# Kernel tuning notes

Hardware: AMD Instinct MI355X
Metric: run time of the kernel (lower is better)

## Reference

```python
"""Hybrid autoregressive decoder trunk with parallel head groups (Hymba-style integration).

Each of DEPTH layers computes
  (shift1, scale1, gate1, shift2, scale2, gate2) = W_ada silu(c) + b_ada
  h = RMSNorm(x) * (1 + scale1) + shift1
  [q | f | i | g | u] = h W_in                      (one combined input projection)
  y_A = HGRN2(q, f, i, g)    (8 heads, state 128x128 per head, causal chunkwise recurrence)
  y_B = MultiScalePool(u)    (4 channel groups, trailing mean windows 2/4/8/16 minus identity)
  x = x + gate1 * ([y_A || y_B] W_out)               (one output projection)
  h = RMSNorm(x) * (1 + scale2) + shift2
  x = x + gate2 * ConvGLU(h)  (up-proj, causal depthwise conv width 3 on gate branch, silu gate, down-proj)
and a final RMSNorm.
Inputs: x (BATCH, SEQ, D_MODEL), c (BATCH, D_MODEL), per-layer weights stacked on a leading DEPTH axis.
Output: (BATCH, SEQ, D_MODEL).
"""
import jax
import jax.numpy as jnp
from jax import lax

D_MODEL = 2048
BATCH = 4
SEQ = 4096
DEPTH = 4

D_HGRN = D_MODEL // 2
HGRN_HEAD_DIM = 128
HGRN_HEADS = D_HGRN // HGRN_HEAD_DIM
D_POOL = D_MODEL - D_HGRN
POOL_WINDOWS = (2, 4, 8, 16)
POOL_GROUPS = len(POOL_WINDOWS)
POOL_GROUP_DIM = D_POOL // POOL_GROUPS
D_MIX = D_HGRN + D_POOL
D_IN = 4 * D_HGRN + D_POOL
D_FF = ((8 * D_MODEL // 3 + 255) // 256) * 256
CONV_WIDTH = 3
CHUNK = 64
N_MOD = 6
EPS = 1e-6


def rms_norm(x, gain):
    xf = x.astype(jnp.float32)
    y = xf * lax.rsqrt(jnp.mean(xf * xf, axis=-1, keepdims=True) + EPS)
    return (y * gain.astype(jnp.float32)).astype(x.dtype)


def hgrn2_chunked(q, k, v, log_f):
    B, S, H, Dk = q.shape
    Dv = v.shape[-1]
    n = S // CHUNK

    def to_chunks(t):
        return t.reshape(B, n, CHUNK, H, t.shape[-1]).transpose(1, 0, 3, 2, 4)

    qc, kc, vc, gc = (to_chunks(t) for t in (q, k, v, log_f))
    causal = jnp.tril(jnp.ones((CHUNK, CHUNK), dtype=bool))[:, :, None]

    def step(state, inp):
        qn, kn, vn, gn = inp
        b = jnp.cumsum(gn, axis=-2)
        diff = b[:, :, :, None, :] - b[:, :, None, :, :]
        decay = jnp.where(causal, jnp.exp(jnp.where(causal, diff, 0.0)), 0.0)
        scores = jnp.einsum('bhtd,bhsd,bhtsd->bhts', qn, kn, decay)
        o = (jnp.einsum('bhts,bhsv->bhtv', scores, vn)
             + jnp.einsum('bhtd,bhdv->bhtv', qn * jnp.exp(b), state))
        b_last = b[:, :, -1:, :]
        state = (jnp.exp(b_last[:, :, 0, :, None]) * state
                 + jnp.einsum('bhsd,bhsv->bhdv', kn * jnp.exp(b_last - b), vn))
        return state, o

    s0 = jnp.zeros((B, H, Dk, Dv), jnp.float32)
    _, o = lax.scan(step, s0, (qc, kc, vc, gc))
    return o.transpose(1, 0, 3, 2, 4).reshape(B, S, H, Dv)


def hgrn2_branch(q, f, i, g, lb, norm_g):
    B, S, _ = q.shape

    def heads(t):
        return t.astype(jnp.float32).reshape(B, S, HGRN_HEADS, HGRN_HEAD_DIM)

    qh = heads(jax.nn.silu(q)) * (HGRN_HEAD_DIM ** -0.5)
    z = heads(f)
    lbh = lb.astype(jnp.float32).reshape(HGRN_HEADS, HGRN_HEAD_DIM)
    log_f = jax.nn.log_sigmoid(z) + jnp.log1p(lbh * jnp.exp(-z))
    kh = (1.0 - lbh) * jax.nn.sigmoid(-z)
    o = hgrn2_chunked(qh, kh, heads(i), log_f)
    o = rms_norm(o, norm_g).reshape(B, S, D_HGRN)
    return (o * jax.nn.silu(g.astype(jnp.float32))).astype(q.dtype)


def pool_branch(u, pool_w, pool_scale):
    B, S, _ = u.shape
    uf = u.astype(jnp.float32).reshape(B, S, POOL_GROUPS, POOL_GROUP_DIM)
    cs = jnp.pad(jnp.cumsum(uf, axis=1), ((0, 0), (1, 0), (0, 0), (0, 0)))
    counts_base = jnp.arange(1, S + 1, dtype=jnp.float32)
    means = []
    for gi, w in enumerate(POOL_WINDOWS):
        csg = cs[:, :, gi]
        prev = jnp.pad(csg, ((0, 0), (w - 1, 0), (0, 0)))[:, :S]
        count = jnp.minimum(counts_base, float(w))
        means.append((csg[:, 1:] - prev) / count[None, :, None])
    pooled = jnp.stack(means, axis=2) - uf
    y = jnp.einsum('bsgd,gde->bsge', pooled, pool_w.astype(jnp.float32)).reshape(B, S, D_POOL)
    return (y * pool_scale.astype(jnp.float32)).astype(u.dtype)


def conv_glu(h, w_up, conv_w, conv_b, w_down):
    a, v = jnp.split(h @ w_up, 2, axis=-1)
    S = a.shape[1]
    ap = jnp.pad(a, ((0, 0), (CONV_WIDTH - 1, 0), (0, 0)))
    conv = conv_b
    for tap in range(CONV_WIDTH):
        conv = conv + conv_w[tap] * ap[:, tap:tap + S]
    return (jax.nn.silu(conv) * v) @ w_down


def setup_inputs(seed: int = 0):
    key = jax.random.key(seed)
    ks = jax.random.split(key, 17)
    f32 = jnp.float32

    def nrm(k, shape, scale):
        return jax.random.normal(k, shape, f32) * scale

    def gain(k, shape):
        return 1.0 + 0.02 * jax.random.normal(k, shape, f32)

    return {
        'x': nrm(ks[0], (BATCH, SEQ, D_MODEL), 1.0),
        'c': nrm(ks[1], (BATCH, D_MODEL), 1.0),
        'ada_w': nrm(ks[2], (DEPTH, D_MODEL, N_MOD * D_MODEL), 0.5 * D_MODEL ** -0.5),
        'ada_b': nrm(ks[3], (DEPTH, N_MOD * D_MODEL), 0.01),
        'mix_norm_g': gain(ks[4], (DEPTH, D_MODEL)),
        'w_in': nrm(ks[5], (DEPTH, D_MODEL, D_IN), D_MODEL ** -0.5),
        'hgrn_lower_bounds': nrm(ks[6], (DEPTH, D_HGRN), 0.1),
        'hgrn_norm_g': gain(ks[7], (DEPTH, HGRN_HEAD_DIM)),
        'pool_w': nrm(ks[8], (DEPTH, POOL_GROUPS, POOL_GROUP_DIM, POOL_GROUP_DIM), POOL_GROUP_DIM ** -0.5),
        'pool_scale': gain(ks[9], (DEPTH, D_POOL)),
        'w_out': nrm(ks[10], (DEPTH, D_MIX, D_MODEL), D_MIX ** -0.5),
        'ffn_norm_g': gain(ks[11], (DEPTH, D_MODEL)),
        'w_up': nrm(ks[12], (DEPTH, D_MODEL, 2 * D_FF), D_MODEL ** -0.5),
        'conv_w': nrm(ks[13], (DEPTH, CONV_WIDTH, D_FF), CONV_WIDTH ** -0.5),
        'conv_b': nrm(ks[14], (DEPTH, D_FF), 0.01),
        'w_down': nrm(ks[15], (DEPTH, D_FF, D_MODEL), D_FF ** -0.5),
        'final_norm_g': gain(ks[16], (D_MODEL,)),
    }


def reference(x, c, ada_w, ada_b, mix_norm_g, w_in, hgrn_lower_bounds, hgrn_norm_g, pool_w,
              pool_scale, w_out, ffn_norm_g, w_up, conv_w, conv_b, w_down, final_norm_g):
    p = jax.nn.softmax(hgrn_lower_bounds.astype(jnp.float32), axis=0)
    lower_bounds = jnp.clip(jnp.cumsum(p, axis=0) - p[0:1], 0.0, 1.0)
    c_act = jax.nn.silu(c)
    for l in range(DEPTH):
        mod = (c_act @ ada_w[l] + ada_b[l])[:, None, :]
        shift1, scale1, gate1, shift2, scale2, gate2 = jnp.split(mod, N_MOD, axis=-1)

        h = rms_norm(x, mix_norm_g[l]) * (1.0 + scale1) + shift1
        proj = h @ w_in[l]
        q, f, i, g, u = jnp.split(proj, [D_HGRN, 2 * D_HGRN, 3 * D_HGRN, 4 * D_HGRN], axis=-1)
        y_a = hgrn2_branch(q, f, i, g, lower_bounds[l], hgrn_norm_g[l])
        y_b = pool_branch(u, pool_w[l], pool_scale[l])
        x = x + gate1 * (jnp.concatenate([y_a, y_b], axis=-1) @ w_out[l])

        h = rms_norm(x, ffn_norm_g[l]) * (1.0 + scale2) + shift2
        x = x + gate2 * conv_glu(h, w_up[l], conv_w[l], conv_b[l], w_down[l])
    return rms_norm(x, final_norm_g)
```

## Files before the change

kernel.hip:

```cpp
#include <hip/hip_runtime.h>
#include <stdint.h>
#include <stdio.h>

namespace cfg {
constexpr int D = 2048, NB = 4, SEQ = 4096, L = 4, M = NB * SEQ;
constexpr int DH = 1024, HD = 128, NH = 8, DP = 1024, DIN = 5120, DFF = 5632, NUP = 11264, CH = 64, NCH = SEQ / CH;
constexpr float EPS = 1e-6f;
constexpr float QSCALE = 0.08838834764831845f;
}
using namespace cfg;

typedef unsigned short bf16_t;
typedef short bf16x8 __attribute__((ext_vector_type(8)));
typedef float f32x4 __attribute__((ext_vector_type(4)));
typedef unsigned u32x4 __attribute__((ext_vector_type(4)));
typedef unsigned u32x2 __attribute__((ext_vector_type(2)));

__device__ __forceinline__ bf16_t f2bf(float f) { unsigned u = __float_as_uint(f); u += 0x7fffu + ((u >> 16) & 1u); return (bf16_t)(u >> 16); }
__device__ __forceinline__ float bf2f(bf16_t b) { return __uint_as_float(((unsigned)b) << 16); }
__device__ __forceinline__ unsigned pk2(float lo, float hi) { return (unsigned)f2bf(lo) | ((unsigned)f2bf(hi) << 16); }
typedef float f32x2_t __attribute__((ext_vector_type(2)));
typedef __bf16 bf16x2_t __attribute__((ext_vector_type(2)));
__device__ __forceinline__ unsigned cvt_pk_bf16_c(float lo, float hi) { const f32x2_t v = {lo, hi}; return __builtin_bit_cast(unsigned, __builtin_convertvector(v, bf16x2_t)); }
__device__ __forceinline__ unsigned cvt_pk_bf16(float lo, float hi) { unsigned r; asm volatile("v_cvt_pk_bf16_f32 %0, %1, %2" : "=v"(r) : "v"(lo), "v"(hi)); return r; }
// ... 411 lines not shown
    LAS unsigned char* gb = lds + grp * 50176;
    LAS float* LS = (LAS float*)gb; LAS unsigned char* vl = gb + 33792;
    f16x8_t lc[4]; u32x4 vr[4];
    int item = O.item(grp);
    if (item >= 0) { const int tg = wl * 64 + lane0; const int bh = item >> 6, n = item & 63; const size_t row0 = (size_t)(bh >> 3) * SEQ + (size_t)n * CH;
        const _Float16* lfc = LF + row0 * DH + (bh & 7) * 128; const bf16_t* vc = V + row0 * DH + (bh & 7) * 128;
#pragma unroll
        for (int j = 0; j < 4; ++j) { const int c = tg + 256 * j; lc[j] = *(const f16x8_t*)(lfc + (size_t)(c >> 4) * DH + (c & 15) * 8); vr[j] = *(const u32x4*)(vc + (size_t)(c >> 4) * DH + (c & 15) * 8); } }
    for (int k = 0; O.item(k) >= 0; k += 2) {
        const int nx = O.item(k + 2 + grp);
        int lane = lane0; asm volatile("" : "+v"(lane));
        const int fr = lane & 15, fq = lane >> 4, tg = wl * 64 + lane;
        if (item >= 0) {
#pragma unroll
            for (int j = 0; j < 4; ++j) { const int c = tg + 256 * j; const f32x8_t ff = __builtin_convertvector(lc[j], f32x8_t); LAS float* d = LS + (c >> 4) * 132 + (c & 15) * 8;
                *(LAS f32x4*)d = (f32x4){ff[0], ff[1], ff[2], ff[3]}; *(LAS f32x4*)(d + 4) = (f32x4){ff[4], ff[5], ff[6], ff[7]};
                *(LAS u32x4*)(vl + vl_off(c >> 4, c & 15)) = vr[j]; }
        }
        asm volatile("s_waitcnt lgkmcnt(0)" ::: "memory"); __syncthreads();
        if (nx >= 0) {
            const int bh = nx >> 6, n = nx & 63; const size_t row0 = (size_t)(bh >> 3) * SEQ + (size_t)n * CH; const _Float16* lfc = LF + row0 * DH + (bh & 7) * 128; const bf16_t* vc = V + row0 * DH + (bh & 7) * 128;
#pragma unroll
            for (int j = 0; j < 4; ++j) { const int c = tg + 256 * j; lc[j] = *(const f16x8_t*)(lfc + (size_t)(c >> 4) * DH + (c & 15) * 8); vr[j] = *(const u32x4*)(vc + (size_t)(c >> 4) * DH + (c & 15) * 8); } }
        if (item >= 0) {
            bf16x8 kf[2][2]; float bl[2];
#pragma unroll
            for (int ps = 0; ps < 2; ++ps) { float lf[2][8], b[2][8]; const int d = 16 * (2 * wl + ps) + fr;
#pragma unroll
                for (int ks = 0; ks < 2; ++ks)
#pragma unroll
                    for (int i = 0; i < 8; ++i) lf[ks][i] = LS[(32 * ks + 8 * fq + i) * 132 + d];
                cumsum_from(lf, fr, fq, b, bl[ps]);
#pragma unroll
                for (int ks = 0; ks < 2; ++ks) { float kv[8];
#pragma unroll
                    for (int i = 0; i < 8; ++i) kv[i] = (1.f - __expf(lf[ks][i])) * __expf(bl[ps] - b[ks][i]);
                    kf[ps][ks] = pack8f(kv); } }
            bf16_t* dsp = DS + (size_t)item * (HD * HD);
#pragma unroll
            for (int c = 0; c < 8; ++c) { f32x4 acc0 = (f32x4){0.f, 0.f, 0.f, 0.f}, acc1 = (f32x4){0.f, 0.f, 0.f, 0.f};
#pragma unroll
                for (int ks = 0; ks < 2; ++ks) { const s16x4 lo = vl_tr_read(vl, 32 * ks + 8 * fq, c, lane), hi = vl_tr_read(vl, 32 * ks + 8 * fq + 4, c, lane);
                    const bf16x8 vf = __builtin_shufflevector(lo, hi, 0, 1, 2, 3, 4, 5, 6, 7);
                    acc0 = __builtin_amdgcn_mfma_f32_16x16x32_bf16(kf[0][ks], vf, acc0, 0, 0, 0);
                    acc1 = __builtin_amdgcn_mfma_f32_16x16x32_bf16(kf[1][ks], vf, acc1, 0, 0, 0); }
                u32x2 o0, o1; o0.x = cvt_pk_bf16_c(acc0.x, acc0.y); o0.y = cvt_pk_bf16_c(acc0.z, acc0.w); o1.x = cvt_pk_bf16_c(acc1.x, acc1.y); o1.y = cvt_pk_bf16_c(acc1.z, acc1.w);
                const auto r0 = __builtin_amdgcn_permlane16_swap(o0.x, o1.x, false, false); const auto r1 = __builtin_amdgcn_permlane16_swap(o0.y, o1.y, false, false);
                u32x4 wv; wv.x = r0[0]; wv.y = r1[0]; wv.z = r0[1]; wv.w = r1[1];
                *(u32x4*)(dsp + (size_t)(16 * c + fr) * HD + 32 * wl + ((fq & 1) ? 16 + 4 * (fq - 1) : 4 * fq)) = wv; }
            if (fq == 0) { DEC[(size_t)item * HD + 32 * wl + fr] = __expf(bl[0]); DEC[(size_t)item * HD + 32 * wl + 16 + fr] = __expf(bl[1]); }
        }
        asm volatile("s_waitcnt lgkmcnt(0)" ::: "memory"); __syncthreads();
        item = nx;
    }
}
__device__ __forceinline__ void acc8(float (&s)[8], const u32x4 r, float sg) {
    s[0] += sg * __uint_as_float(r.x << 16); s[1] += sg * __uint_as_float(r.x & 0xffff0000u); s[2] += sg * __uint_as_float(r.y << 16); s[3] += sg * __uint_as_float(r.y & 0xffff0000u);
    s[4] += sg * __uint_as_float(r.z << 16); s[5] += sg * __uint_as_float(r.z & 0xffff0000u); s[6] += sg * __uint_as_float(r.w << 16); s[7] += sg * __uint_as_float(r.w & 0xffff0000u); }
template <int W> __device__ __forceinline__ void pool_item(const bf16_t* up, bf16_t* pp, int ldo, int t0) {
    u32x4 pv[W], ur[16];
    if (t0 > 0) {
#pragma unroll
        for (int k = 0; k < W; ++k) pv[k] = *(const u32x4*)(up + (ptrdiff_t)(k - W) * DP); }
#pragma unroll
    for (int i = 0; i < 16; ++i) ur[i] = *(const u32x4*)(up + (size_t)i * DP);
    float sum[8];
#pragma unroll
    for (int j = 0; j < 8; ++j) sum[j] = 0.f;
    if (t0 > 0) {
#pragma unroll
        for (int k = 0; k < W; ++k) acc8(sum, pv[k], 1.f); }
#pragma unroll
    for (int i = 0; i < 16; ++i) { float u[8]; unpack8(ur[i], u);
#pragma unroll
        for (int j = 0; j < 8; ++j) sum[j] += u[j];
        if (i >= W) acc8(sum, ur[i >= W ? i - W : 0], -1.f); else if (t0 > 0) acc8(sum, pv[i < W ? i : 0], -1.f);
        const float inv = (t0 > 0 || i + 1 >= W) ? 1.f / (float)W : 1.f / (float)(i + 1);
        u32x4 o; o.x = cvt_pk_bf16_c(sum[0] * inv - u[0], sum[1] * inv - u[1]); o.y = cvt_pk_bf16_c(sum[2] * inv - u[2], sum[3] * inv - u[3]);
        o.z = cvt_pk_bf16_c(sum[4] * inv - u[4], sum[5] * inv - u[5]); o.w = cvt_pk_bf16_c(sum[6] * inv - u[6], sum[7] * inv - u[7]);
        *(u32x4*)(pp + (size_t)i * ldo) = o; }
}
__device__ __forceinline__ void pool_elem(const bf16_t* U, bf16_t* PO, int ldo, int cid, int G, int tid) {
    if (tid < 256) return;
    const int pw = cid * 4 + ((tid - 256) >> 6), lane = tid & 63;
    for (int wi = pw; wi < (M / 32) * 4; wi += G * 4) {
        const int g = __builtin_amdgcn_readfirstlane(wi & 3), rp = wi >> 2, r16 = 2 * rp + (lane >> 5), oct = 32 * g + (lane & 31); const int row0 = 16 * r16, t0 = row0 % SEQ;
        const bf16_t* up = U + (size_t)row0 * DP + oct * 8; bf16_t* pp = PO + xs_off(row0, DH + oct * 8);
        if (g == 0) pool_item<2>(up, pp, ldo, t0); else if (g == 1) pool_item<4>(up, pp, ldo, t0); else if (g == 2) pool_item<8>(up, pp, ldo, t0); else pool_item<16>(up, pp, ldo, t0);
    }
}
__device__ __forceinline__ void hgrn_h2(LAS unsigned char* lds, bf16_t* DS, const float* DEC, int cid, int G, int tid) {
    if (tid < 256) { const int lane = tid & 63; LAS float* DL = (LAS float*)(lds + (tid >> 6) * 32768);
      for (int g = cid * 256 + tid; g < NB * NH * HD * (HD / 8); g += G * 256) {
        const int bh = g >> 11, v = (g >> 4) & 127, d = (g & 15) * 8;
        bf16_t* p = DS + (size_t)bh * NCH * (HD * HD) + (size_t)v * HD + d; const float* dp = DEC + (size_t)bh * NCH * HD;
        float S[8];
#pragma unroll
        for (int j = 0; j < 8; ++j) S[j] = 0.f;
        u32x4 raw[16];
#pragma unroll
        for (int j = 0; j < 16; ++j) raw[j] = *(const u32x4*)(p + (size_t)j * (HD * HD));
        asm volatile("s_waitcnt lgkmcnt(0)" ::: "memory");
#pragma unroll
        for (int h = 0; h < 4; ++h) { f32x4 t[8];
#pragma unroll
            for (int j = 0; j < 8; ++j) t[j] = *(const f32x4*)(dp + 4 * (lane + 64 * (8 * h + j)));
#pragma unroll
            for (int j = 0; j < 8; ++j) *(LAS f32x4*)(DL + 4 * (lane + 64 * (8 * h + j))) = t[j]; }
        asm volatile("s_waitcnt lgkmcnt(0)" ::: "memory");
#pragma unroll 1
        for (int n0 = 0; n0 < NCH; n0 += 16) {
#pragma unroll
            for (int j = 0; j < 16; ++j) { u32x4 o; o.x = cvt_pk_bf16_c(S[0], S[1]); o.y = cvt_pk_bf16_c(S[2], S[3]); o.z = cvt_pk_bf16_c(S[4], S[5]); o.w = cvt_pk_bf16_c(S[6], S[7]);
                float t[8]; unpack8(raw[j], t);
                if (n0 + 16 < NCH) raw[j] = *(const u32x4*)(p + (size_t)(n0 + 16 + j) * (HD * HD));
                *(u32x4*)(p + (size_t)(n0 + j) * (HD * HD)) = o;
                const f32x4 dc0 = *(const LAS f32x4*)(DL + (n0 + j) * HD + d), dc1 = *(const LAS f32x4*)(DL + (n0 + j) * HD + d + 4);
                S[0] = dc0.x * S[0] + t[0]; S[1] = dc0.y * S[1] + t[1]; S[2] = dc0.z * S[2] + t[2]; S[3] = dc0.w * S[3] + t[3];
                S[4] = dc1.x * S[4] + t[4]; S[5] = dc1.y * S[5] + t[5]; S[6] = dc1.z * S[6] + t[6]; S[7] = dc1.w * S[7] + t[7]; } }
      } }
}

constexpr int H3_ITEM_LDS = 67584;
__device__ __forceinline__ int h3_item(int cid, int G, int grp, int p) {
    if (G == 256) { if (p >= 4) return NB * NH * NCH; const int x = cid & 7, q = (cid >> 3) + 32 * (2 * p + grp); return ((((x >> 1) * 8 + (q & 7)) << 6) + 32 * (x & 1) + (q >> 3)); }
    return cid + grp * G + 2 * G * p;
}
__device__ __forceinline__ void hgrn_h3(LAS unsigned char* lds, const bf16_t* Q, const _Float16* LF, const bf16_t* V, const bf16_t* SG, const bf16_t* SP, const float* gn, bf16_t* YAB, int cid, int G, int tid) {
    const int w = __builtin_amdgcn_readfirstlane(tid >> 6), lane0 = tid & 63, grp = w >> 2, wl = w & 3, tt = grp ? 3 - wl : wl;
    LAS unsigned char* gb = lds + grp * H3_ITEM_LDS;
    LAS float* BM = (LAS float*)(gb + H_BM); LAS unsigned char* KB = gb + H_KB; LAS unsigned char* vl = gb + H_VL;
    f16x8_t lc[4]; u32x4 vr[4];
    int item = h3_item(cid, G, grp, 0);
    if (item < NB * NH * NCH) { const int tg = wl * 64 + lane0; const int bh = item >> 6, n = item & 63; const size_t row0 = (size_t)(bh >> 3) * SEQ + (size_t)n * CH; const _Float16* lfc = LF + row0 * DH + (bh & 7) * 128; const bf16_t* vc = V + row0 * DH + (bh & 7) * 128;
#pragma unroll
        for (int j = 0; j < 4; ++j) { const int c = tg + 256 * j; lc[j] = *(const f16x8_t*)(lfc + (size_t)(c >> 4) * DH + (c & 15) * 8); vr[j] = *(const u32x4*)(vc + (size_t)(c >> 4) * DH + (c & 15) * 8); } }
    for (int p = 0; h3_item(cid, G, 0, p) < NB * NH * NCH; ++p, item = h3_item(cid, G, grp, p)) {
        const bool act = item < NB * NH * NCH;
        int lane = lane0; asm volatile("" : "+v"(lane));
        const int fr = lane & 15, fq = lane >> 4, tg = wl * 64 + lane;
        const int bh = item >> 6, n = item & 63, b_ = bh >> 3, h = bh & 7; const size_t row0 = (size_t)b_ * SEQ + (size_t)n * CH;
        const size_t grow = row0 + 16 * tt + fr;
        const bf16_t* spp = SP + (size_t)item * (HD * HD);
        bf16x8 sf[3][8]; u32x4 qr[4];
        if (act) {
#pragma unroll
            for (int kd = 0; kd < 2; ++kd)
#pragma unroll
                for (int vt = 0; vt < 8; ++vt) sf[kd][vt] = *(const bf16x8*)(spp + (size_t)(16 * vt + fr) * HD + 32 * kd + 8 * fq);
#pragma unroll
            for (int kd = 0; kd < 4; ++kd) qr[kd] = *(const u32x4*)(Q + grow * DH + h * 128 + 32 * kd + 8 * fq);
        }
        if (act) {
#pragma unroll
            for (int j = 0; j < 4; ++j) { const int c = tg + 256 * j; const f32x8_t ff = __builtin_convertvector(lc[j], f32x8_t); LAS float* d = BM + (c >> 4) * 132 + (c & 15) * 8;
                *(LAS f32x4*)d = (f32x4){ff[0], ff[1], ff[2], ff[3]}; *(LAS f32x4*)(d + 4) = (f32x4){ff[4], ff[5], ff[6], ff[7]};
                *(LAS u32x4*)(vl + vl_off(c >> 4, c & 15)) = vr[j]; }
        }
        asm volatile("s_waitcnt lgkmcnt(0)" ::: "memory"); __syncthreads();
        if (act) {
#pragma unroll
            for (int ps = 0; ps < 2; ++ps) { float lf[2][8], b[2][8], blast; const int d = 16 * (2 * wl + ps) + fr; unsigned kpk[2][8];
#pragma unroll
                for (int ks = 0; ks < 2; ++ks)
#pragma unroll
                    for (int i = 0; i < 8; ++i) lf[ks][i] = BM[(32 * ks + 8 * fq + i) * 132 + d];
                cumsum_from(lf, fr, fq, b, blast);
#pragma unroll
                for (int ks = 0; ks < 2; ++ks) { const float rend = bperm(b[ks][7], fr + 16 * (fq | 1));
#pragma unroll
                    for (int i = 0; i < 8; ++i) { const int s_ = 32 * ks + 8 * fq + i; BM[s_ * 132 + d] = b[ks][i];
                        const float kv = (1.f - __expf(lf[ks][i])) * __expf(rend - b[ks][i]);
                        const float ko = __int_as_float(__builtin_amdgcn_update_dpp(0, __float_as_int(kv), 0xB1, 0xf, 0xf, true));
                        kpk[ks][i] = cvt_pk_bf16_c(kv, ko); } }
                if ((fr & 1) == 0) {
#pragma unroll
                    for (int ks = 0; ks < 2; ++ks)
#pragma unroll
                        for (int i = 0; i < 8; ++i) *(LAS unsigned*)(KB + ((32 * ks + 8 * fq + i) * 136 + d) * 2) = kpk[ks][i]; } }
        }
        asm volatile("s_waitcnt lgkmcnt(0)" ::: "memory"); __syncthreads();
        {   const int nx = h3_item(cid, G, grp, p + 1);
            if (nx < NB * NH * NCH) { const int bh2 = nx >> 6, n2 = nx & 63; const size_t r2 = (size_t)(bh2 >> 3) * SEQ + (size_t)n2 * CH; const _Float16* lfc = LF + r2 * DH + (bh2 & 7) * 128; const bf16_t* vc = V + r2 * DH + (bh2 & 7) * 128;
#pragma unroll
                for (int j = 0; j < 4; ++j) { const int c = tg + 256 * j; lc[j] = *(const f16x8_t*)(lfc + (size_t)(c >> 4) * DH + (c & 15) * 8); }
                (void)vc; } }
        if (act) {
            f32x4 acc[8], pt[4];
#pragma unroll
            for (int vt = 0; vt < 8; ++vt) sf[2][vt] = *(const bf16x8*)(spp + (size_t)(16 * vt + fr) * HD + 32 * 2 + 8 * fq);
            const int vsw = (fq & 1) ? 16 + 4 * (fq - 1) : 4 * fq;
            u32x4 sgw[4];
#pragma unroll
            for (int vt = 0; vt < 8; ++vt) acc[vt] = (f32x4){0.f, 0.f, 0.f, 0.f};
#pragma unroll
            for (int st = 0; st < 4; ++st) pt[st] = (f32x4){0.f, 0.f, 0.f, 0.f};
#pragma unroll
            for (int kd = 0; kd < 4; ++kd) {
                float q8[8], bt[8]; unpack8(qr[kd], q8);
                { const f32x4 b0 = *(const LAS f32x4*)(BM + (16 * tt + fr) * 132 + 32 * kd + 8 * fq), b1 = *(const LAS f32x4*)(BM + (16 * tt + fr) * 132 + 32 * kd + 8 * fq + 4);
                  bt[0] = b0.x; bt[1] = b0.y; bt[2] = b0.z; bt[3] = b0.w; bt[4] = b1.x; bt[5] = b1.y; bt[6] = b1.z; bt[7] = b1.w; }
#pragma unroll
                for (int st = 0; st < 4; ++st) if (st <= tt) {
                    const f32x4 r0 = *(const LAS f32x4*)(BM + (16 * st + 15) * 132 + 32 * kd + 8 * fq), r1 = *(const LAS f32x4*)(BM + (16 * st + 15) * 132 + 32 * kd + 8 * fq + 4);
                    float e[8]; e[0] = q8[0] * __expf(bt[0] - r0.x); e[1] = q8[1] * __expf(bt[1] - r0.y); e[2] = q8[2] * __expf(bt[2] - r0.z); e[3] = q8[3] * __expf(bt[3] - r0.w);
                    e[4] = q8[4] * __expf(bt[4] - r1.x); e[5] = q8[5] * __expf(bt[5] - r1.y); e[6] = q8[6] * __expf(bt[6] - r1.z); e[7] = q8[7] * __expf(bt[7] - r1.w);
                    const bf16x8 qf = pack8f(e);
                    const bf16x8 kf = *(const LAS bf16x8*)(KB + ((16 * st + fr) * 136 + 32 * kd + 8 * fq) * 2);
// ... 183 lines not shown
            ss += bperm(ss, lane ^ 1); ss += bperm(ss, lane ^ 2); ss += bperm(ss, lane ^ 4); ss += bperm(ss, lane ^ 8);
            if ((lane & 15) == 0) rss[4 * j + (lane >> 4)] = ss; }
    }
}

#define XB_TMO      128
#define XB_XCNT(j)  (256  + 64 * (j))
#define XB_XSUB(j)  (1280 + 64 * (j))
#define XB_XGEN(j)  (2304 + 64 * (j))
#define XB_TOP      3328
#define XB_TOPGEN   3392
#define XCD_BAR_WORDS 3456
#define XB_SPIN_CAP (1u << 18)
__device__ __forceinline__ unsigned xb_ld(unsigned* p)              { return __hip_atomic_load(p, __ATOMIC_RELAXED, __HIP_MEMORY_SCOPE_AGENT); }
__device__ __forceinline__ unsigned xb_add(unsigned* p, unsigned v) { return __hip_atomic_fetch_add(p, v, __ATOMIC_RELAXED, __HIP_MEMORY_SCOPE_AGENT); }
__device__ __forceinline__ unsigned xb_xcc_id() { return (unsigned)__builtin_amdgcn_s_getreg((3 << 11) | 20) & 0xFu; }
#define XB_SPIN(cond, bar) do { unsigned _sp = 0; while (cond) { __builtin_amdgcn_s_sleep(1); \
    if ((++_sp & 255u) == 0u) { if (xb_ld(&(bar)[XB_TMO])) break; if (_sp > XB_SPIN_CAP) { atomicAdd(&(bar)[XB_TMO], 1u); break; } } } } while (0)
struct XcdBarrier { unsigned* bar; unsigned x; volatile LAS unsigned* st; bool t0; };
__device__ __forceinline__ XcdBarrier xcd_barrier_post(unsigned* bar, volatile LAS unsigned* st, bool t0) {
    XcdBarrier b; b.bar = bar; b.x = xb_xcc_id(); b.st = st; b.t0 = t0;
    if (b.t0) (void)xb_add(&bar[XB_XCNT(b.x)], 1u);
    return b;
}
__device__ __forceinline__ void xcd_barrier_complete(unsigned* bar, unsigned x, unsigned& nloc, unsigned& nx) {
    const unsigned G = gridDim.x * gridDim.y * gridDim.z;
    unsigned sum, cnt, mine, sp = 0u;
    for (;;) {
        sum = 0u; cnt = 0u; mine = 0u;
#pragma unroll
        for (unsigned j = 0; j < 16; ++j) { const unsigned c = xb_ld(&bar[XB_XCNT(j)]); sum += c; cnt += (c > 0u) ? 1u : 0u; mine = (j == x) ? c : mine; }
        if (sum == G) break;
        __builtin_amdgcn_s_sleep(1);
        if ((++sp & 255u) == 0u) { if (xb_ld(&bar[XB_TMO])) break; if (sp > XB_SPIN_CAP) { atomicAdd(&bar[XB_TMO], 1u); break; } }
    }
    nloc = mine > 0u ? mine : 1u; nx = cnt > 0u ? cnt : 1u;
}
__device__ __forceinline__ void xcd_barrier(const XcdBarrier& b) {
    asm volatile("s_waitcnt vmcnt(0)" ::: "memory");
    __syncthreads();
    if (b.t0) {
        unsigned* bar = b.bar;
        __builtin_amdgcn_s_waitcnt(0);
        unsigned nloc = b.st[0], nx = b.st[1];
        if (nloc == 0u) { xcd_barrier_complete(bar, b.x, nloc, nx); b.st[0] = nloc; b.st[1] = nx; }
        const unsigned old = xb_add(&bar[XB_XSUB(b.x)], 1u);
        const unsigned gen = old / nloc;
        if (old + 1u == (gen + 1u) * nloc) {
            __builtin_amdgcn_fence(__ATOMIC_RELEASE, "agent");
            asm volatile("s_waitcnt vmcnt(0)" ::: "memory");
            const unsigned og = xb_add(&bar[XB_TOP], 1u);
            const unsigned tg = og / nx;
            if (og + 1u == (tg + 1u) * nx) xb_add(&bar[XB_TOPGEN], 1u);
            else XB_SPIN(xb_ld(&bar[XB_TOPGEN]) == tg, bar);
            __builtin_amdgcn_fence(__ATOMIC_ACQUIRE, "agent");
            xb_add(&bar[XB_XGEN(b.x)], 1u);
            asm volatile("s_waitcnt vmcnt(0)" ::: "memory");
        } else {
            XB_SPIN(xb_ld(&bar[XB_XGEN(b.x)]) == gen, bar);
            __builtin_amdgcn_fence(__ATOMIC_ACQUIRE, "agent");
            asm volatile("s_waitcnt vmcnt(0)" ::: "memory");
        }
    }
    __syncthreads();
}

__device__ __forceinline__ void group_barrier(unsigned* ctl, int cid, int G, bool t0, volatile LAS unsigned* misc) {
    asm volatile("s_waitcnt vmcnt(0)" ::: "memory");
    __syncthreads();
    if (t0) {
        unsigned* cnt = ctl + 8192 + 64 * (cid & 7); unsigned* xid = ctl + 8192 + 1024; unsigned* tmo = ctl + 4096 + XB_TMO;
        unsigned st = misc[0];
        if (st == 0u) { const unsigned mine = xb_ld(&xid[cid]); bool same = true; for (int j = (cid & 7); j < G; j += 8) same = same && (xb_ld(&xid[j]) == mine); st = same ? 1u : 2u; misc[0] = st; }
        if (st != 1u) { __builtin_amdgcn_fence(__ATOMIC_RELEASE, "agent"); asm volatile("s_waitcnt vmcnt(0)" ::: "memory"); }
        const unsigned n = (unsigned)((G - (cid & 7) + 7) / 8);
        const unsigned old = xb_add(cnt, 1u), target = (old / n + 1u) * n; unsigned sp = 0u;
        while (xb_ld(cnt) < target) { __builtin_amdgcn_s_sleep(1); if ((++sp & 255u) == 0u) { if (xb_ld(tmo)) break; if (sp > XB_SPIN_CAP) { atomicAdd(tmo, 1u); break; } } }
        __builtin_amdgcn_fence(__ATOMIC_ACQUIRE, "agent");
        asm volatile("s_waitcnt vmcnt(0)" ::: "memory");
    }
    __syncthreads();
}

constexpr int NWAVES = 8, NTHR = NWAVES * 64;
constexpr int RING_BYTES = 131072, LDS_BYTES = 163840, MISC_OFF = LDS_BYTES - 256;
constexpr int CW_BAR = 4096;
enum { PH_PRO_A = 0, PH_PRO_B = 1, PH_PRO_C = 2, PH_LAYER0 = 3, PH_PER_LAYER = 8, PH_FINAL = PH_LAYER0 + PH_PER_LAYER * L, NPHASE = PH_FINAL + 1 };
enum { LP_IN = 0, LP_H1 = 1, LP_H2 = 2, LP_H3 = 3, LP_OUT = 4, LP_UP = 5, LP_FIX = 6, LP_DOWN = 7 };
struct MKArgs { const float* in[17]; float* out; unsigned char* ws; int ph_lo, ph_hi; };
static_assert(sizeof(MKArgs) == 19 * 8 + 8, "MKArgs has no padding");

__global__ void __launch_bounds__(NTHR, 2) mk_fwd(MKArgs args) {
    extern __shared__ __attribute__((aligned(16))) unsigned char lds_raw[];
    LAS unsigned char* lds = (LAS unsigned char*)lds_raw;
    volatile LAS unsigned* MISC = (volatile LAS unsigned*)(lds + MISC_OFF);
    const int wid_s = __builtin_amdgcn_readfirstlane((int)threadIdx.x >> 6), G = gridDim.x;
#define MK_TID() (wid_s * 64 + lane_id_opaque())
    unsigned char* ws = args.ws;
    for (int u = MK_TID(); u < (LDS_BYTES - RING_BYTES) / 4; u += NTHR) ((LAS unsigned*)(lds + RING_BYTES))[u] = 0u;
    __syncthreads();
    const int lo = args.ph_lo, hi = args.ph_hi;
    XcdBarrier bar; bar.bar = (unsigned*)(ws + O_CTL) + CW_BAR; bar.x = 0; bar.st = nullptr; bar.t0 = false;
    if (hi - lo > 1) bar = xcd_barrier_post((unsigned*)(ws + O_CTL) + CW_BAR, MISC + 8, MK_TID() == 0);
    if (MK_TID() == 0) __hip_atomic_store((unsigned*)(ws + O_CTL) + 8192 + 1024 + blockIdx.x, xb_xcc_id(), __ATOMIC_RELAXED, __HIP_MEMORY_SCOPE_AGENT);
#define IN(k) (lo <= (k) && (k) < hi)
#define SEAM(k) do { if ((k) + 1 < hi) { XcdBarrier bl_ = bar; asm volatile("" : "+s"(bl_.bar), "+s"(bl_.x)); bl_.t0 = (MK_TID() == 0); xcd_barrier(bl_); } } while (0)
#define GSEAM(k) do { if ((k) + 1 < hi) { if (G == 256) { unsigned* gc_ = (unsigned*)(ws + O_CTL); int cq_ = (int)blockIdx.x; asm volatile("" : "+s"(gc_), "+s"(cq_)); \
        group_barrier(gc_, cq_, G, MK_TID() == 0, MISC + 12); } else SEAM(k); } } while (0)
#define PHASE_OPAQUE() size_t zoff_ = 0; int cid = (int)blockIdx.x; asm volatile("" : "+s"(zoff_), "+s"(cid)); unsigned char* wsl = ws + zoff_; const int tid = MK_TID()
    if (IN(PH_PRO_A)) { PHASE_OPAQUE(); pro_a(lds, args.in, wsl, cid, G, tid); SEAM(PH_PRO_A); }
    if (IN(PH_PRO_B)) { PHASE_OPAQUE(); pro_b(args.in, wsl, cid, G, tid);
        pg8::Gemm g{(const bf16_t*)(wsl + O_WTOUT) + 16 * 256 * 64, (const bf16_t*)(wsl + O_WTPL)}; FoldOrder S; S.init(G, cid);
        EpiFold E{(bf16_t*)(wsl + O_WTOUT)};
        pg8::gemm_phase<EpiFold, FoldOrder, 64, 256, 256, 4 * 256 * 64 * 2, PG8_ALIGN, PG8_SP2, false, pg8::NoPre, 256 * 64 * 2, (long)256 * D * 2>(lds, g, S, E, tid);
        SEAM(PH_PRO_B); }
    if (IN(PH_PRO_C)) { PHASE_OPAQUE(); pro_c(lds, args.in, wsl, cid, G, tid); SEAM(PH_PRO_C); }
    for (int l = 0; l < L; ++l) {
        const int base = PH_LAYER0 + PH_PER_LAYER * l;
        if (IN(base + LP_IN)) {
            PHASE_OPAQUE();
            pg8::Gemm g{(const bf16_t*)(wsl + O_XS), (const bf16_t*)(wsl + O_WTIN) + (size_t)l * DIN * D}; pg8::InOrder S; S.init(G, cid);
            const FillRstd<pg8::InOrder> FR{lds, (const float*)(wsl + O_RSS1), &S, tid};
            EpiIn E{(const LAS float*)(lds + RSTD_OFF), (const float*)(wsl + O_SW1) + (size_t)l * NB * DIN, (const float*)(wsl + O_LB) + l * DH,
                    (bf16_t*)(wsl + O_Q), (bf16_t*)(wsl + O_V), (bf16_t*)(wsl + O_SG), (bf16_t*)(wsl + O_U), (_Float16*)(wsl + O_LF)};
            pg8::gemm_phase<EpiIn, pg8::InOrder, 64, 64, D, 0, PG8_ALIGN, PG8_SP2, false, FillRstd<pg8::InOrder>, 256 * 64 * 2, (long)256 * D * 2, false, 256 * 64 * 2, (long)256 * D * 2>(lds, g, S, E, tid, FR);
            hgrn_h1(lds, (const _Float16*)(wsl + O_LF), (const bf16_t*)(wsl + O_V), (bf16_t*)(wsl + O_DS), (float*)(wsl + O_DEC), S, tid);
            SEAM(base + LP_IN);
        }
        if (IN(base + LP_H1)) {
            PHASE_OPAQUE();
            pool_elem((const bf16_t*)(wsl + O_U), (bf16_t*)(wsl + O_YAB), 64, cid, G, tid);
            hgrn_h2(lds, (bf16_t*)(wsl + O_DS), (const float*)(wsl + O_DEC), cid, G, tid);
            SEAM(base + LP_H1);
        }
        if (IN(base + LP_H3)) {
            PHASE_OPAQUE();
            hgrn_h3(lds, (const bf16_t*)(wsl + O_Q), (const _Float16*)(wsl + O_LF), (const bf16_t*)(wsl + O_V), (const bf16_t*)(wsl + O_SG), (const bf16_t*)(wsl + O_DS), args.in[7] + l * HD, (bf16_t*)(wsl + O_YAB), cid, G, tid);
            GSEAM(base + LP_H3);
        }
        if (IN(base + LP_OUT)) {
            PHASE_OPAQUE();
            pg8::Gemm g{(const bf16_t*)(wsl + O_YAB), (const bf16_t*)(wsl + O_WTOUT) + (size_t)l * D * D}; pg8::StaticOrder S; S.init(M, D, G, cid, 4);
            bf16_t* X = (bf16_t*)(wsl + O_X);
            EpiRes E{l == 0 ? (const void*)args.in[0] : (const void*)X, X, (const float*)(wsl + O_MOD) + (size_t)l * NB * 6 * D + 2 * D, (const float*)(wsl + O_GS2) + (size_t)l * NB * D, (bf16_t*)(wsl + O_XS), (float*)(wsl + O_RSS2), l == 0 ? 1 : 0, 0};
            pg8::gemm_phase<EpiRes, pg8::StaticOrder, 64, 64, D, 0, PG8_ALIGN, PG8_SP2, false, pg8::NoPre, 256 * 64 * 2, (long)256 * D * 2, false, 256 * 64 * 2, (long)256 * D * 2>(lds, g, S, E, tid);
            GSEAM(base + LP_OUT);
        }
        if (IN(base + LP_UP)) {
            PHASE_OPAQUE();
            pg8::Gemm g{(const bf16_t*)(wsl + O_XS), (const bf16_t*)(wsl + O_WTUP) + (size_t)l * NUP * D}; pg8::StaticOrder S; S.init(M, NUP, G, cid);
            const FillRstd<pg8::StaticOrder> FR{lds, (const float*)(wsl + O_RSS2), &S, tid};
            EpiUp E{(const LAS float*)(lds + RSTD_OFF), (const float*)(wsl + O_SW2) + (size_t)l * NB * NUP, args.in[13] + (size_t)l * 3 * DFF, args.in[14] + (size_t)l * DFF, (bf16_t*)(wsl + O_ACT), (float*)(wsl + O_HA), (float*)(wsl + O_HV)};
            pg8::gemm_phase<EpiUp, pg8::StaticOrder, 64, 64, D, 0, PG8_ALIGN, PG8_SP2, true, FillRstd<pg8::StaticOrder>, 256 * 64 * 2, (long)256 * D * 2, false, 256 * 64 * 2, (long)256 * D * 2>(lds, g, S, E, tid, FR);
            SEAM(base + LP_UP);
        }
        if (IN(base + LP_FIX)) {
            PHASE_OPAQUE();
            const float* cw = args.in[13] + (size_t)l * 3 * DFF; const float* cb = args.in[14] + (size_t)l * DFF;
            const float* HA = (const float*)(wsl + O_HA); const float* HV = (const float*)(wsl + O_HV); bf16_t* ACT = (bf16_t*)(wsl + O_ACT);
            const bool byg = (G == 256);
            for (int it = byg ? (cid >> 3) * NTHR + tid : cid * NTHR + tid; it < (byg ? 16 : 128) * (DFF / 4); it += (byg ? 32 : G) * NTHR) {
                const int kb = (byg ? 16 * (cid & 7) : 0) + it / (DFF / 4), j = (it % (DFF / 4)) * 4; if ((kb & 31) == 0) continue;
                const f32x4 am2 = *(const f32x4*)(HA + ((size_t)(kb - 1) * 4 + 2) * DFF + j), am1 = *(const f32x4*)(HA + ((size_t)(kb - 1) * 4 + 3) * DFF + j);
                const f32x4 a0 = *(const f32x4*)(HA + ((size_t)kb * 4 + 0) * DFF + j), a1 = *(const f32x4*)(HA + ((size_t)kb * 4 + 1) * DFF + j);
                const f32x4 v0 = *(const f32x4*)(HV + ((size_t)kb * 2 + 0) * DFF + j), v1 = *(const f32x4*)(HV + ((size_t)kb * 2 + 1) * DFF + j);
                const f32x4 cbv = *(const f32x4*)(cb + j), w0 = *(const f32x4*)(cw + j), w1 = *(const f32x4*)(cw + DFF + j), w2 = *(const f32x4*)(cw + 2 * DFF + j);
                const f32x4 c0 = cbv + w0 * am2 + w1 * am1 + w2 * a0, c1 = cbv + w0 * am1 + w1 * a0 + w2 * a1;
                const f32x4 o0 = silu4(c0) * v0, o1 = silu4(c1) * v1;
                u32x2 p0, p1; p0.x = cvt_pk_bf16(o0.x, o0.y); p0.y = cvt_pk_bf16(o0.z, o0.w); p1.x = cvt_pk_bf16(o1.x, o1.y); p1.y = cvt_pk_bf16(o1.z, o1.w);
                bf16_t* ap = ACT + (size_t)(kb >> 1) * (256 * DFF) + (size_t)(j >> 6) * (256 * 64) + (128 * (kb & 1)) * 64 + (j & 63);
                *(u32x2*)ap = p0; *(u32x2*)(ap + 64) = p1;
            }
            GSEAM(base + LP_FIX);
        }
        if (IN(base + LP_DOWN)) {
            PHASE_OPAQUE();
            pg8::Gemm g{(const bf16_t*)(wsl + O_ACT), (const bf16_t*)(wsl + O_WTDN) + (size_t)l * D * DFF}; pg8::StaticOrder S; S.init(M, D, G, cid, 4);
            const bool lastl = (l == L - 1); bf16_t* X = (bf16_t*)(wsl + O_X);
            EpiRes E{X, (void*)X, (const float*)(wsl + O_MOD) + (size_t)l * NB * 6 * D + 5 * D, (const float*)(wsl + O_GS1) + (size_t)(lastl ? 0 : l + 1) * NB * D, lastl ? (bf16_t*)nullptr : (bf16_t*)(wsl + O_XS), (float*)(wsl + O_RSS1), 0, 0};
            pg8::gemm_phase<EpiRes, pg8::StaticOrder, 64, 64, DFF, 0, PG8_ALIGN, PG8_SP2, false, pg8::NoPre, 256 * 64 * 2, (long)256 * DFF * 2, true, 256 * 64 * 2, (long)256 * DFF * 2>(lds, g, S, E, tid);
            GSEAM(base + LP_DOWN);
        }
    }
    if (IN(PH_FINAL)) {
        PHASE_OPAQUE();
        const float* RSS1 = (const float*)(wsl + O_RSS1); const float* fin_g = args.in[16]; const bf16_t* X = (const bf16_t*)(wsl + O_X);
        const int lane = tid & 63, wv = wid_s;
        const bool byg = (G == 256);
        for (int row = byg ? 2048 * (cid & 7) + (cid >> 3) * NWAVES + wv : cid * NWAVES + wv; row < (byg ? 2048 * (cid & 7) + 2048 : M); row += (byg ? 32 : G) * NWAVES) {
            float s = (lane < 32) ? RSS1[(size_t)row * 32 + lane] : 0.f;
#pragma unroll
            for (int o = 32; o >= 1; o >>= 1) s += bperm(s, lane ^ o);
            const float r = rsqrtf(s * (1.f / D) + EPS);
            float* orow = args.out + (size_t)row * D; const bf16_t* xrow = X + (size_t)row * D;
#pragma unroll
            for (int j = 0; j < 4; ++j) { const int c = j * 512 + lane * 8; const f16x8_t hh = *(const f16x8_t*)(xrow + c); const f32x8_t ff = __builtin_convertvector(hh, f32x8_t);
                const f32x4 g0 = *(const f32x4*)(fin_g + c), g1 = *(const f32x4*)(fin_g + c + 4);
                *(f32x4*)(orow + c) = (f32x4){ff[0], ff[1], ff[2], ff[3]} * r * g0; *(f32x4*)(orow + c + 4) = (f32x4){ff[4], ff[5], ff[6], ff[7]} * r * g1; }
        }
    }
#undef PHASE_OPAQUE
#undef IN
#undef SEAM
}

static void mk_launch(const MKArgs& base, int lo, int hi, int grid, hipStream_t stream) {
    MKArgs a = base; a.ph_lo = lo; a.ph_hi = hi;
    hipLaunchKernelGGL(mk_fwd, dim3(grid), dim3(NTHR), LDS_BYTES, stream, a);
}

extern "C" void kernel_launch(void* const* d_in, const int* in_sizes, int n_in, void* d_out, int out_size, void* d_ws, size_t ws_size, hipStream_t stream) {
    static int grid = 0;
    if (grid == 0) {
        if (n_in != 17 || ws_size < WS_END) { fprintf(stderr, "kernel_launch: unexpected n_in %d or ws_size %zu < %zu\n", n_in, ws_size, (size_t)WS_END); grid = -1; return; }
        int dev = 0, cus = 0;
        if (hipGetDevice(&dev) != hipSuccess || hipDeviceGetAttribute(&cus, hipDeviceAttributeMultiprocessorCount, dev) != hipSuccess) { grid = -1; return; }
        if (hipFuncSetAttribute((const void*)mk_fwd, hipFuncAttributeMaxDynamicSharedMemorySize, LDS_BYTES) != hipSuccess) { fprintf(stderr, "kernel_launch: hipFuncSetAttribute failed\n"); grid = -1; return; }
        int per_cu = 0; (void)hipOccupancyMaxActiveBlocksPerMultiprocessor(&per_cu, (const void*)mk_fwd, NTHR, LDS_BYTES); (void)hipGetLastError();
        grid = cus;
    }
    if (grid < 0) return;
    char* ws = (char*)d_ws; float* out = (float*)d_out;
    (void)hipMemsetAsync(ws + O_CTL, 0, SZ_CTL, stream);
    MKArgs a{}; for (int i = 0; i < 17; ++i) a.in[i] = (const float*)d_in[i]; a.out = out; a.ws = (unsigned char*)d_ws;

    mk_launch(a, 0, NPHASE, grid, stream);
}
```

Baseline: 6.497 ms.

## Remap HGRN phases to per-team work and replace grid seams with team barriers

When the grid has 256 blocks, work in the pool, HGRN state-pass and chunk-output phases is remapped so each team of blocks owns a fixed set of batch-head pairs. The grid-wide seams after the input projection and state pass become barriers that synchronise only those teams. This is meant to cut global synchronisation cost and improve locality between dependent phases. The last layer's down-projection seam goes back to a full barrier and the final norm uses a plain row mapping; the correctness of the custom barrier and the work partition is the main risk.

```diff
diff --git a/kernel.hip b/kernel.hip
--- a/kernel.hip
+++ b/kernel.hip
@@ -517,16 +517,20 @@
 }
 __device__ __forceinline__ void pool_elem(const bf16_t* U, bf16_t* PO, int ldo, int cid, int G, int tid) {
     if (tid < 256) return;
-    const int pw = cid * 4 + ((tid - 256) >> 6), lane = tid & 63;
-    for (int wi = pw; wi < (M / 32) * 4; wi += G * 4) {
-        const int g = __builtin_amdgcn_readfirstlane(wi & 3), rp = wi >> 2, r16 = 2 * rp + (lane >> 5), oct = 32 * g + (lane & 31); const int row0 = 16 * r16, t0 = row0 % SEQ;
+    const bool team = (G == 256);
+    const int vidq = 32 * (cid & 7) + (cid >> 3), pmq = vidq >> 2, pq = vidq & 3;
+    const int pw = team ? ((tid - 256) >> 6) : cid * 4 + ((tid - 256) >> 6), lane = tid & 63;
+    for (int wi = pw; wi < (team ? 8 : (M / 32) * 4); wi += (team ? 4 : G * 4)) {
+        const int g = __builtin_amdgcn_readfirstlane(team ? pq : (wi & 3)), rp = team ? 8 * pmq + wi : (wi >> 2), r16 = 2 * rp + (lane >> 5), oct = 32 * g + (lane & 31); const int row0 = 16 * r16, t0 = row0 % SEQ;
         const bf16_t* up = U + (size_t)row0 * DP + oct * 8; bf16_t* pp = PO + xs_off(row0, DH + oct * 8);
         if (g == 0) pool_item<2>(up, pp, ldo, t0); else if (g == 1) pool_item<4>(up, pp, ldo, t0); else if (g == 2) pool_item<8>(up, pp, ldo, t0); else pool_item<16>(up, pp, ldo, t0);
     }
 }
 __device__ __forceinline__ void hgrn_h2(LAS unsigned char* lds, bf16_t* DS, const float* DEC, int cid, int G, int tid) {
     if (tid < 256) { const int lane = tid & 63; LAS float* DL = (LAS float*)(lds + (tid >> 6) * 32768);
-      for (int g = cid * 256 + tid; g < NB * NH * HD * (HD / 8); g += G * 256) {
+      const bool team = (G == 256); const int vidq = 32 * (cid & 7) + (cid >> 3), pmq = vidq >> 2, pq = vidq & 3;
+      const int g0 = team ? (((pmq >> 4) * 8 + 2 * pq) << 11) + 256 * (pmq & 15) + tid : cid * 256 + tid;
+      for (int g = g0; g < NB * NH * HD * (HD / 8); g += (team ? NB * NH * HD * (HD / 8) : G * 256)) {
         const int bh = g >> 11, v = (g >> 4) & 127, d = (g & 15) * 8;
         bf16_t* p = DS + (size_t)bh * NCH * (HD * HD) + (size_t)v * HD + d; const float* dp = DEC + (size_t)bh * NCH * HD;
         float S[8];
@@ -558,7 +562,8 @@
 
 constexpr int H3_ITEM_LDS = 67584;
 __device__ __forceinline__ int h3_item(int cid, int G, int grp, int p) {
-    if (G == 256) { if (p >= 4) return NB * NH * NCH; const int x = cid & 7, q = (cid >> 3) + 32 * (2 * p + grp); return ((((x >> 1) * 8 + (q & 7)) << 6) + 32 * (x & 1) + (q >> 3)); }
+    if (G == 256) { if (p >= 4) return NB * NH * NCH; const int vidq = 32 * (cid & 7) + (cid >> 3), pm = vidq >> 2, pq = vidq & 3, k = 2 * p + grp;
+        return ((((pm >> 4) * 8 + 2 * pq + (k >> 2)) << 6) + (pm & 15) * 4 + (k & 3)); }
     return cid + grp * G + 2 * G * p;
 }
 __device__ __forceinline__ void hgrn_h3(LAS unsigned char* lds, const bf16_t* Q, const _Float16* LF, const bf16_t* V, const bf16_t* SG, const bf16_t* SP, const float* gn, bf16_t* YAB, int cid, int G, int tid) {
@@ -908,6 +913,30 @@
     __syncthreads();
 }
 
+__device__ __forceinline__ void team_barrier(unsigned* ctl, int cid, int G, bool t0, volatile LAS unsigned* misc) {
+    asm volatile("s_waitcnt vmcnt(0)" ::: "memory");
+    __syncthreads();
+    if (t0) {
+        unsigned* xid = ctl + 8192 + 1024; unsigned* tmo = ctl + 4096 + XB_TMO;
+        unsigned st = misc[0];
+        if (st == 0u) { const unsigned mine = xb_ld(&xid[cid]); bool same = true; for (int j = (cid & 7); j < G; j += 8) same = same && (xb_ld(&xid[j]) == mine); st = same ? 1u : 2u; misc[0] = st; }
+        const int vidq = 32 * (cid & 7) + (cid >> 3), T = ((vidq >> 2) >> 4) * 4 + (vidq & 3), xh = cid & 1;
+        unsigned* tb = ctl + 16384 + 256 * T;
+        if (st != 1u) { __builtin_amdgcn_fence(__ATOMIC_RELEASE, "agent"); asm volatile("s_waitcnt vmcnt(0)" ::: "memory"); }
+        const unsigned old = xb_add(tb + 64 * xh, 1u), g = old / 8u;
+        if (old + 1u == (g + 1u) * 8u) {
+            if (st == 1u) { __builtin_amdgcn_fence(__ATOMIC_RELEASE, "agent"); asm volatile("s_waitcnt vmcnt(0)" ::: "memory"); }
+            const unsigned ot = xb_add(tb + 128, 1u);
+            if (ot + 1u == (g + 1u) * 2u) xb_add(tb + 192, 1u);
+        }
+        unsigned sp = 0u;
+        while (xb_ld(tb + 192) <= g) { __builtin_amdgcn_s_sleep(1); if ((++sp & 255u) == 0u) { if (xb_ld(tmo)) break; if (sp > XB_SPIN_CAP) { atomicAdd(tmo, 1u); break; } } }
+        __builtin_amdgcn_fence(__ATOMIC_ACQUIRE, "agent");
+        asm volatile("s_waitcnt vmcnt(0)" ::: "memory");
+    }
+    __syncthreads();
+}
+
 constexpr int NWAVES = 8, NTHR = NWAVES * 64;
 constexpr int RING_BYTES = 131072, LDS_BYTES = 163840, MISC_OFF = LDS_BYTES - 256;
 constexpr int CW_BAR = 4096;
@@ -933,6 +962,8 @@
 #define SEAM(k) do { if ((k) + 1 < hi) { XcdBarrier bl_ = bar; asm volatile("" : "+s"(bl_.bar), "+s"(bl_.x)); bl_.t0 = (MK_TID() == 0); xcd_barrier(bl_); } } while (0)
 #define GSEAM(k) do { if ((k) + 1 < hi) { if (G == 256) { unsigned* gc_ = (unsigned*)(ws + O_CTL); int cq_ = (int)blockIdx.x; asm volatile("" : "+s"(gc_), "+s"(cq_)); \
         group_barrier(gc_, cq_, G, MK_TID() == 0, MISC + 12); } else SEAM(k); } } while (0)
+#define TSEAM(k) do { if ((k) + 1 < hi) { if (G == 256) { unsigned* gc_ = (unsigned*)(ws + O_CTL); int cq_ = (int)blockIdx.x; asm volatile("" : "+s"(gc_), "+s"(cq_)); \
+        team_barrier(gc_, cq_, G, MK_TID() == 0, MISC + 12); } else SEAM(k); } } while (0)
 #define PHASE_OPAQUE() size_t zoff_ = 0; int cid = (int)blockIdx.x; asm volatile("" : "+s"(zoff_), "+s"(cid)); unsigned char* wsl = ws + zoff_; const int tid = MK_TID()
     if (IN(PH_PRO_A)) { PHASE_OPAQUE(); pro_a(lds, args.in, wsl, cid, G, tid); SEAM(PH_PRO_A); }
     if (IN(PH_PRO_B)) { PHASE_OPAQUE(); pro_b(args.in, wsl, cid, G, tid);
@@ -951,13 +982,13 @@
                     (bf16_t*)(wsl + O_Q), (bf16_t*)(wsl + O_V), (bf16_t*)(wsl + O_SG), (bf16_t*)(wsl + O_U), (_Float16*)(wsl + O_LF)};
             pg8::gemm_phase<EpiIn, pg8::InOrder, 64, 64, D, 0, PG8_ALIGN, PG8_SP2, false, FillRstd<pg8::InOrder>, 256 * 64 * 2, (long)256 * D * 2, false, 256 * 64 * 2, (long)256 * D * 2>(lds, g, S, E, tid, FR);
             hgrn_h1(lds, (const _Float16*)(wsl + O_LF), (const bf16_t*)(wsl + O_V), (bf16_t*)(wsl + O_DS), (float*)(wsl + O_DEC), S, tid);
-            SEAM(base + LP_IN);
+            TSEAM(base + LP_IN);
         }
         if (IN(base + LP_H1)) {
             PHASE_OPAQUE();
             pool_elem((const bf16_t*)(wsl + O_U), (bf16_t*)(wsl + O_YAB), 64, cid, G, tid);
             hgrn_h2(lds, (bf16_t*)(wsl + O_DS), (const float*)(wsl + O_DEC), cid, G, tid);
-            SEAM(base + LP_H1);
+            TSEAM(base + LP_H1);
         }
         if (IN(base + LP_H3)) {
             PHASE_OPAQUE();
@@ -1005,15 +1036,14 @@
             const bool lastl = (l == L - 1); bf16_t* X = (bf16_t*)(wsl + O_X);
             EpiRes E{X, (void*)X, (const float*)(wsl + O_MOD) + (size_t)l * NB * 6 * D + 5 * D, (const float*)(wsl + O_GS1) + (size_t)(lastl ? 0 : l + 1) * NB * D, lastl ? (bf16_t*)nullptr : (bf16_t*)(wsl + O_XS), (float*)(wsl + O_RSS1), 0, 0};
             pg8::gemm_phase<EpiRes, pg8::StaticOrder, 64, 64, DFF, 0, PG8_ALIGN, PG8_SP2, false, pg8::NoPre, 256 * 64 * 2, (long)256 * DFF * 2, true, 256 * 64 * 2, (long)256 * DFF * 2>(lds, g, S, E, tid);
-            GSEAM(base + LP_DOWN);
+            if (l + 1 < L) GSEAM(base + LP_DOWN); else SEAM(base + LP_DOWN);
         }
     }
     if (IN(PH_FINAL)) {
         PHASE_OPAQUE();
         const float* RSS1 = (const float*)(wsl + O_RSS1); const float* fin_g = args.in[16]; const bf16_t* X = (const bf16_t*)(wsl + O_X);
         const int lane = tid & 63, wv = wid_s;
-        const bool byg = (G == 256);
-        for (int row = byg ? 2048 * (cid & 7) + (cid >> 3) * NWAVES + wv : cid * NWAVES + wv; row < (byg ? 2048 * (cid & 7) + 2048 : M); row += (byg ? 32 : G) * NWAVES) {
+        for (int row = cid * NWAVES + wv; row < M; row += G * NWAVES) {
             float s = (lane < 32) ? RSS1[(size_t)row * 32 + lane] : 0.f;
 #pragma unroll
             for (int o = 32; o >= 1; o >>= 1) s += bperm(s, lane ^ o);
```

After: 6.464 ms. No clear change (-0.5%).
